# Optimization experiments

Hardware: AMD Instinct MI355X
Metric: run time of the kernel (lower is better)

Reference implementation:

```python
"""One inference step of a hybrid decoder trunk (DEPTH layers) for a prompt group and a sample group sharing the same weights.

Per layer (pre-norm, plain residual adds):
  h = RMSNorm(x); u = h @ w_in  (single combined input projection, columns partitioned among head groups)
    group A (POOL_WIDTH ch, 4 channel groups): causal multi-scale mean pooling over trailing windows 2/4/8/16
        minus the token itself, per-group linear map, per-channel scale
    group B (CONV_CH ch): Conformer conv module: GLU -> causal depthwise conv (width 31) -> LayerNorm over channels
        -> swish; its final pointwise projection is the B-rows of the shared output projection
  x = x + concat(A, B) @ w_out
  x = x + CrossAttn(RMSNorm(x), memory K/V)   (4 heads, 256 memory tokens, memory RMS-normalised)
  x = x + SwiGLU(RMSNorm(x))
Final RMSNorm.

Inputs:
  x_prompt (BATCH, SEQ, D_MODEL)          positions 0..SEQ-1
  x_sample (DEC_BATCH, DEC_SEQ, D_MODEL)  positions PAST_LEN..PAST_LEN+DEC_SEQ-1
  mem_prompt (BATCH, N_MEM, D_MODEL)
  state_pool (DEPTH, DEC_BATCH, POOL_HIST, POOL_WIDTH)   last 15 pooling-input rows
  state_conv (DEPTH, DEC_BATCH, CONV_HIST, CONV_CH)      last 30 depthwise-conv-input rows
  cache_mem_k, cache_mem_v (DEPTH, DEC_BATCH, N_MEM, MEM_HEADS, MEM_HEAD_DIM)
  weights (leading DEPTH axis except g_final)
Outputs (tuple):
  y_prompt (BATCH, SEQ, D_MODEL), y_sample (DEC_BATCH, DEC_SEQ, D_MODEL),
  new_state_pool_prompt (DEPTH, BATCH, POOL_HIST, POOL_WIDTH), new_state_pool_sample (DEPTH, DEC_BATCH, POOL_HIST, POOL_WIDTH),
  new_state_conv_prompt (DEPTH, BATCH, CONV_HIST, CONV_CH), new_state_conv_sample (DEPTH, DEC_BATCH, CONV_HIST, CONV_CH),
  new_cache_mem_k_prompt, new_cache_mem_v_prompt (DEPTH, BATCH, N_MEM, MEM_HEADS, MEM_HEAD_DIM)
"""
import math
import jax, jax.numpy as jnp
from jax import lax

D_MODEL = 1024
BATCH = 8
SEQ = 2048
DEPTH = 1
DEC_BATCH = 128
DEC_SEQ = 1
PAST_LEN = 16384

MIX = D_MODEL
POOL_WIDTH = MIX // 2
POOL_WINDOWS = (2, 4, 8, 16)
POOL_GROUPS = len(POOL_WINDOWS)
POOL_GROUP_W = POOL_WIDTH // POOL_GROUPS
POOL_HIST = max(POOL_WINDOWS) - 1
CONV_CH = MIX - POOL_WIDTH
CONV_K = 31
CONV_HIST = CONV_K - 1
IN_COLS = POOL_WIDTH + 2 * CONV_CH
N_MEM = 256
MEM_HEADS = 4
MEM_HEAD_DIM = D_MODEL // MEM_HEADS
D_FF = -(-8 * D_MODEL // (3 * 256)) * 256
EPS = 1e-6


def rmsnorm(x, g):
    xf = x.astype(jnp.float32)
    y = xf * lax.rsqrt(jnp.mean(xf * xf, axis=-1, keepdims=True) + EPS)
    return (y * g.astype(jnp.float32)).astype(x.dtype)


def pool_mixer(a_ext, start_pos, w_map, b_map, scale):
    B, T, C = a_ext.shape
    L = T - POOL_HIST
    af = a_ext.astype(jnp.float32)
    csum = jnp.concatenate([jnp.zeros((B, 1, C), jnp.float32), jnp.cumsum(af, axis=1)], axis=1)
    pos = start_pos + jnp.arange(L)
    outs = []
    for g, w in enumerate(POOL_WINDOWS):
        sl = slice(g * POOL_GROUP_W, (g + 1) * POOL_GROUP_W)
        cg = csum[..., sl]
        win_sum = cg[:, POOL_HIST + 1:] - cg[:, POOL_HIST + 1 - w: POOL_HIST + 1 - w + L]
        cnt = jnp.minimum(w, pos + 1).astype(jnp.float32)[None, :, None]
        outs.append(win_sum / cnt - af[:, POOL_HIST:, sl])
    d = jnp.concatenate(outs, axis=-1).reshape(B, L, POOL_GROUPS, POOL_GROUP_W)
    y = jnp.einsum('blgc,gcd->blgd', d, w_map.astype(jnp.float32)).reshape(B, L, C)
    y = (y + b_map.astype(jnp.float32)) * scale.astype(jnp.float32)
    return y.astype(a_ext.dtype)


def conv_mixer(g_ext, w_dw, b_dw, ln_g, ln_b):
    y = lax.conv_general_dilated(g_ext, w_dw[:, None, :], window_strides=(1,), padding='VALID',
                                 dimension_numbers=('NWC', 'WIO', 'NWC'), feature_group_count=CONV_CH)
    yf = (y + b_dw).astype(jnp.float32)
    mu = jnp.mean(yf, axis=-1, keepdims=True)
    var = jnp.mean(jnp.square(yf - mu), axis=-1, keepdims=True)
    yn = (yf - mu) * lax.rsqrt(var + EPS) * ln_g.astype(jnp.float32) + ln_b.astype(jnp.float32)
    return jax.nn.silu(yn).astype(g_ext.dtype)


def mem_kv(mem, g_mem, w_k, w_v):
    B = mem.shape[0]
    m = rmsnorm(mem, g_mem)
    k = (m @ w_k).reshape(B, N_MEM, MEM_HEADS, MEM_HEAD_DIM)
    v = (m @ w_v).reshape(B, N_MEM, MEM_HEADS, MEM_HEAD_DIM)
    return k, v


def cross_attn(h, k, v, w_q, w_o):
    B, L, _ = h.shape
    q = (h @ w_q).reshape(B, L, MEM_HEADS, MEM_HEAD_DIM)
    s = jnp.einsum('blhd,bmhd->bhlm', q, k).astype(jnp.float32) / math.sqrt(MEM_HEAD_DIM)
    p = jax.nn.softmax(s, axis=-1).astype(v.dtype)
    o = jnp.einsum('bhlm,bmhd->blhd', p, v).reshape(B, L, D_MODEL)
    return o @ w_o


def layer(x, pool_hist, conv_hist, start_pos, mk, mv, g_mix, w_in, pool_map_w, pool_map_b, pool_scale,
          conv_dw_w, conv_dw_b, conv_ln_g, conv_ln_b, w_out, g_attn, w_q, w_o, g_ffn, w_gate, w_up, w_down):
    h = rmsnorm(x, g_mix)
    u = h @ w_in
    a = u[..., :POOL_WIDTH]
    val = u[..., POOL_WIDTH:POOL_WIDTH + CONV_CH]
    gate = u[..., POOL_WIDTH + CONV_CH:]
    glu = val * jax.nn.sigmoid(gate)
    a_ext = jnp.concatenate([pool_hist, a], axis=1)
    g_ext = jnp.concatenate([conv_hist, glu], axis=1)
    ya = pool_mixer(a_ext, start_pos, pool_map_w, pool_map_b, pool_scale)
    yb = conv_mixer(g_ext, conv_dw_w, conv_dw_b, conv_ln_g, conv_ln_b)
    x = x + jnp.concatenate([ya, yb], axis=-1) @ w_out
    x = x + cross_attn(rmsnorm(x, g_attn), mk, mv, w_q, w_o)
    h = rmsnorm(x, g_ffn)
    x = x + (jax.nn.silu(h @ w_gate) * (h @ w_up)) @ w_down
    return x, a_ext[:, -POOL_HIST:], g_ext[:, -CONV_HIST:]


def setup_inputs(seed: int = 0) -> dict:
    key = jax.random.key(seed)
    ks = jax.random.split(key, 32)
    f32 = jnp.float32

    def nrm(k, shape, scale=1.0):
        return jax.random.normal(k, shape, f32) * scale

    def gain(k, shape):
        return 1.0 + 0.05 * jax.random.normal(k, shape, f32)

    return {
        "x_prompt": nrm(ks[0], (BATCH, SEQ, D_MODEL)),
        "x_sample": nrm(ks[1], (DEC_BATCH, DEC_SEQ, D_MODEL)),
        "mem_prompt": nrm(ks[2], (BATCH, N_MEM, D_MODEL)),
        "state_pool": nrm(ks[3], (DEPTH, DEC_BATCH, POOL_HIST, POOL_WIDTH)),
        "state_conv": nrm(ks[4], (DEPTH, DEC_BATCH, CONV_HIST, CONV_CH), 0.5),
        "cache_mem_k": nrm(ks[5], (DEPTH, DEC_BATCH, N_MEM, MEM_HEADS, MEM_HEAD_DIM)),
        "cache_mem_v": nrm(ks[6], (DEPTH, DEC_BATCH, N_MEM, MEM_HEADS, MEM_HEAD_DIM)),
        "g_mix": gain(ks[7], (DEPTH, D_MODEL)),
        "w_in": nrm(ks[8], (DEPTH, D_MODEL, IN_COLS), D_MODEL ** -0.5),
        "pool_map_w": nrm(ks[9], (DEPTH, POOL_GROUPS, POOL_GROUP_W, POOL_GROUP_W), POOL_GROUP_W ** -0.5),
        "pool_map_b": nrm(ks[10], (DEPTH, POOL_WIDTH), 0.02),
        "pool_scale": gain(ks[11], (DEPTH, POOL_WIDTH)),
        "conv_dw_w": nrm(ks[12], (DEPTH, CONV_K, CONV_CH), CONV_K ** -0.5),
        "conv_dw_b": nrm(ks[13], (DEPTH, CONV_CH), 0.02),
        "conv_ln_g": gain(ks[14], (DEPTH, CONV_CH)),
        "conv_ln_b": nrm(ks[15], (DEPTH, CONV_CH), 0.02),
        "w_out": nrm(ks[16], (DEPTH, MIX, D_MODEL), MIX ** -0.5),
        "g_attn": gain(ks[17], (DEPTH, D_MODEL)),
        "g_mem": gain(ks[18], (DEPTH, D_MODEL)),
        "w_q": nrm(ks[19], (DEPTH, D_MODEL, D_MODEL), D_MODEL ** -0.5),
        "w_k": nrm(ks[20], (DEPTH, D_MODEL, D_MODEL), D_MODEL ** -0.5),
        "w_v": nrm(ks[21], (DEPTH, D_MODEL, D_MODEL), D_MODEL ** -0.5),
        "w_o": nrm(ks[22], (DEPTH, D_MODEL, D_MODEL), D_MODEL ** -0.5),
        "g_ffn": gain(ks[23], (DEPTH, D_MODEL)),
        "w_gate": nrm(ks[24], (DEPTH, D_MODEL, D_FF), D_MODEL ** -0.5),
        "w_up": nrm(ks[25], (DEPTH, D_MODEL, D_FF), D_MODEL ** -0.5),
        "w_down": nrm(ks[26], (DEPTH, D_FF, D_MODEL), D_FF ** -0.5),
        "g_final": gain(ks[27], (D_MODEL,)),
    }


def reference(x_prompt, x_sample, mem_prompt, state_pool, state_conv, cache_mem_k, cache_mem_v,
              g_mix, w_in, pool_map_w, pool_map_b, pool_scale, conv_dw_w, conv_dw_b, conv_ln_g, conv_ln_b,
              w_out, g_attn, g_mem, w_q, w_k, w_v, w_o, g_ffn, w_gate, w_up, w_down, g_final):
    xp, xs = x_prompt, x_sample
    pool_p, pool_s, conv_p, conv_s, mk_p, mv_p = [], [], [], [], [], []
    for l in range(DEPTH):
        shared = (g_mix[l], w_in[l], pool_map_w[l], pool_map_b[l], pool_scale[l], conv_dw_w[l], conv_dw_b[l],
                  conv_ln_g[l], conv_ln_b[l], w_out[l], g_attn[l], w_q[l], w_o[l], g_ffn[l], w_gate[l], w_up[l],
                  w_down[l])
        mk, mv = mem_kv(mem_prompt, g_mem[l], w_k[l], w_v[l])
        zp = jnp.zeros((xp.shape[0], POOL_HIST, POOL_WIDTH), xp.dtype)
        zc = jnp.zeros((xp.shape[0], CONV_HIST, CONV_CH), xp.dtype)
        xp, hp, cp = layer(xp, zp, zc, 0, mk, mv, *shared)
        xs, hs, cs = layer(xs, state_pool[l], state_conv[l], PAST_LEN, cache_mem_k[l], cache_mem_v[l], *shared)
        pool_p.append(hp); pool_s.append(hs); conv_p.append(cp); conv_s.append(cs)
        mk_p.append(mk); mv_p.append(mv)
    y_prompt = rmsnorm(xp, g_final)
    y_sample = rmsnorm(xs, g_final)
    return (y_prompt, y_sample, jnp.stack(pool_p), jnp.stack(pool_s), jnp.stack(conv_p), jnp.stack(conv_s),
            jnp.stack(mk_p), jnp.stack(mv_p))
```

## Files before the change

### kernel.hip

```cpp
#include <hip/hip_runtime.h>
#include <hip/hip_cooperative_groups.h>
#include <cstdio>
#include <cstdint>
namespace cg = cooperative_groups;
namespace pg8 {
#define PG8_LAS __attribute__((address_space(3)))
typedef unsigned short bf16_t;
typedef short bf16x8 __attribute__((ext_vector_type(8)));
typedef float f32x4 __attribute__((ext_vector_type(4)));
typedef unsigned u32x4 __attribute__((ext_vector_type(4)));
constexpr int BM = 256, BK = 64, HALF = 128, HTB = HALF * BK * 2  , STAGE_BYTES = 8 * HTB, NXCD = 8, WGM = 8;

__host__ __device__ __forceinline__ int lds_byte(int r, int c) { const int st = (r >> 4) * 2 + (c >> 5), rr = r & 15, cc = c & 31, ob = rr * 64 + cc * 2; return st * 1024 + (ob ^ (((ob >> 9) & 1) << 5)); }
__host__ __device__ __forceinline__ void stage_rc(int b, int& R, int& C) { const int st = b / 1024, sb = b % 1024, swz = sb ^ (((sb >> 9) & 1) << 5); R = (st >> 1) * 16 + swz / 64; C = (st & 1) * 32 + (swz % 64) / 2; }
__host__ __device__ __forceinline__ int perm32(int rho) { const int n = rho >> 4, i = rho & 15; return 8 * (i >> 2) + 4 * n + (i & 3); }

struct Unit { int pm, pn; };
struct Gemm { const bf16_t* A; const bf16_t* Bt; int M, N, K; };

struct StaticOrder {
    int nM, nN, nwg, G, c;
    __host__ __device__ void init(int M, int N, int G_, int c_) { nM = M / BM; nN = N / BM; nwg = nM * nN; G = G_; c = c_; }
    __host__ __device__ bool next(int i, Unit& u) const {
        const long L = (long)i * G + c; if (L >= nwg) return false;
// ... 42 lines not shown
        }
    }
};
struct EpiKV {
    static constexpr bool PERM = true, AFTER_DRAIN = false;
    float* outK; float* outV; bf16_t* KB;
    __device__ __forceinline__ void operator()(const f32x4 (&acc)[2][2][4][2], const Unit& u, int wr, int wc, int fr, int fq) const {
        const int row0 = u.pm * BM + wr * 64 + fr, cl = wc * 32 + 8 * fq;
#pragma unroll
        for (int ai = 0; ai < 2; ++ai)
#pragma unroll
            for (int m = 0; m < 4; ++m) { const int row = row0 + ai * HALF + m * 16;
#pragma unroll
                for (int bj = 0; bj < 2; ++bj) { const int col = u.pn * 256 + bj * HALF + cl; const f32x4 v0 = acc[ai][bj][m][0], v1 = acc[ai][bj][m][1];
                    if (u.pn < 4) { float* o = outK + (size_t)row * 1024 + col; *(f32x4*)o = v0; *(f32x4*)(o + 4) = v1; *(u32x4*)(KB + (size_t)row * 1024 + col) = pack8(v0, v1); }
                    else { float* o = outV + (size_t)row * 1024 + (col - 1024); *(f32x4*)o = v0; *(f32x4*)(o + 4) = v1; } } }
    }
};
struct EpiPlain {
    static constexpr bool PERM = true, AFTER_DRAIN = false;
    bf16_t* O; int ldc;
    __device__ __forceinline__ void operator()(const f32x4 (&acc)[2][2][4][2], const Unit& u, int wr, int wc, int fr, int fq) const {
        const int row0 = u.pm * BM + wr * 64 + fr, cl = wc * 32 + 8 * fq;
#pragma unroll
        for (int ai = 0; ai < 2; ++ai)
#pragma unroll
            for (int m = 0; m < 4; ++m) { const int row = row0 + ai * HALF + m * 16;
#pragma unroll
                for (int bj = 0; bj < 2; ++bj) { const int col = u.pn * 256 + bj * HALF + cl; *(u32x4*)(O + (size_t)row * ldc + col) = pack8(acc[ai][bj][m][0], acc[ai][bj][m][1]); } }
    }
};
template <bool RES_BF16> struct EpiRes {
    static constexpr bool PERM = true, AFTER_DRAIN = false;
    const void* resid; bf16_t* xb; float* ssq;
    __device__ __forceinline__ void operator()(const f32x4 (&acc)[2][2][4][2], const Unit& u, int wr, int wc, int fr, int fq) const {
        const int row0 = u.pm * BM + wr * 64 + fr, cl = wc * 32 + 8 * fq;
#pragma unroll
        for (int ai = 0; ai < 2; ++ai)
#pragma unroll
            for (int m = 0; m < 4; ++m) { const int row = row0 + ai * HALF + m * 16; float ss = 0.f;
#pragma unroll
                for (int bj = 0; bj < 2; ++bj) { const size_t off = (size_t)row * 1024 + u.pn * 256 + bj * HALF + cl;
                    f32x4 r0, r1;
                    if (RES_BF16) { const u32x4 w = *(const u32x4*)((const bf16_t*)resid + off);
                        r0 = (f32x4){__builtin_bit_cast(float, w.x << 16), __builtin_bit_cast(float, w.x & 0xffff0000u), __builtin_bit_cast(float, w.y << 16), __builtin_bit_cast(float, w.y & 0xffff0000u)};
                        r1 = (f32x4){__builtin_bit_cast(float, w.z << 16), __builtin_bit_cast(float, w.z & 0xffff0000u), __builtin_bit_cast(float, w.w << 16), __builtin_bit_cast(float, w.w & 0xffff0000u)}; }
                    else { r0 = *(const f32x4*)((const float*)resid + off); r1 = *(const f32x4*)((const float*)resid + off + 4); }
                    const f32x4 x0 = r0 + acc[ai][bj][m][0], x1 = r1 + acc[ai][bj][m][1];
                    *(u32x4*)(xb + off) = pack8(x0, x1);
                    ss += ((x0[0] * x0[0] + x0[1] * x0[1]) + (x0[2] * x0[2] + x0[3] * x0[3])) + ((x1[0] * x1[0] + x1[1] * x1[1]) + (x1[2] * x1[2] + x1[3] * x1[3])); }
                ss += __shfl_xor(ss, 16); ss += __shfl_xor(ss, 32);
                if (fq == 0) ssq[(size_t)row * 16 + u.pn * 4 + wc] = ss; }
    }
};
struct EpiQ {
    static constexpr bool PERM = true, AFTER_DRAIN = false;
    const float* ssq; bf16_t* Q; float scale;
    __device__ __forceinline__ void operator()(const f32x4 (&acc)[2][2][4][2], const Unit& u, int wr, int wc, int fr, int fq) const {
        const int row0 = u.pm * BM + wr * 64 + fr, cl = wc * 32 + 8 * fq;
#pragma unroll
        for (int ai = 0; ai < 2; ++ai)
#pragma unroll
            for (int m = 0; m < 4; ++m) { const int row = row0 + ai * HALF + m * 16; const float rs = rstd16(ssq + (size_t)row * 16) * scale;
#pragma unroll
                for (int bj = 0; bj < 2; ++bj) { const size_t off = (size_t)row * 1024 + u.pn * 256 + bj * HALF + cl;
                    *(u32x4*)(Q + off) = pack8(acc[ai][bj][m][0] * rs, acc[ai][bj][m][1] * rs); } }
    }
};
struct EpiGU {
    static constexpr bool PERM = true, AFTER_DRAIN = false;
    const float* ssq; bf16_t* F;
    __device__ __forceinline__ void operator()(const f32x4 (&acc)[2][2][4][2], const Unit& u, int wr, int wc, int fr, int fq) const {
        const int row0 = u.pm * BM + wr * 64 + fr, cl = wc * 32 + 8 * fq;
#pragma unroll
        for (int ai = 0; ai < 2; ++ai)
#pragma unroll
            for (int m = 0; m < 4; ++m) { const int row = row0 + ai * HALF + m * 16; const float rs = rstd16(ssq + (size_t)row * 16);
                f32x4 o0, o1;
#pragma unroll
                for (int j = 0; j < 4; ++j) { const float g0 = acc[ai][0][m][0][j] * rs, g1 = acc[ai][0][m][1][j] * rs;
// ... 165 lines not shown
        for (int i = 0; i < 8; ++i) v[i] = v[i] * gk[k0 + (lane >> 3) + 8 * i]; }
#pragma unroll
    for (int i = 0; i < 8; ++i) { LAS float* d = scr + ((lane >> 3) + 8 * i) * 33 + 4 * (lane & 7); d[0] = v[i].x; d[1] = v[i].y; d[2] = v[i].z; d[3] = v[i].w; }
    LDS_WAIT();
    const int c = lane & 7;
#pragma unroll
    for (int j = 0; j < 4; ++j) { const int n = (lane >> 3) + 8 * j; const LAS float* s = scr + (8 * c) * 33 + n;
        u32x4 o; o.x = pk2(s[0 * 33], s[1 * 33]); o.y = pk2(s[2 * 33], s[3 * 33]); o.z = pk2(s[4 * 33], s[5 * 33]); o.w = pk2(s[6 * 33], s[7 * 33]);
        *(u32x4*)(WT + (size_t)(dst_row0 + n) * K + k0 + 8 * c) = o; }
    LDS_WAIT();
}
__device__ __forceinline__ void rms_load(const float* xrow, int lane, f32x4 (&v)[4]) {
    const f32x4* xr = (const f32x4*)xrow + lane;
#pragma unroll
    for (int j = 0; j < 4; ++j) v[j] = xr[64 * j];
}
__device__ __forceinline__ void rms_finish(const f32x4 (&v)[4], const float* g, bf16* orow, int lane) {
    const f32x4* gr = (const f32x4*)g + lane; float s = 0.f;
#pragma unroll
    for (int j = 0; j < 4; ++j) s += (v[j].x * v[j].x + v[j].y * v[j].y) + (v[j].z * v[j].z + v[j].w * v[j].w);
    const float rstd = 1.0f / sqrtf(wave_sum(s) * (1.0f / DM) + EPS);
    unsigned long long* o8 = (unsigned long long*)orow + lane;
#pragma unroll
    for (int j = 0; j < 4; ++j) { const f32x4 gg = gr[64 * j]; const f32x4 o = v[j] * rstd * gg;
        o8[64 * j] = (unsigned long long)pk2(o.x, o.y) | ((unsigned long long)pk2(o.z, o.w) << 32); }
}

struct Args { const float* in[28]; float* out; unsigned char* ws; int ph_lo, ph_hi; };

__device__ __forceinline__ void p0_prologue(const Args& a, LAS unsigned char* lds, int bid, int G, int tid, int lane, int wave) {
    unsigned char* ws = a.ws;
    LAS float* scr = (LAS float*)(lds + wave * 16384);
    const int gw = bid * 8 + wave, NGW = G * 8;
    constexpr int I_IN = 16 * 48, I_SQ = 16 * 32, I_GU = 16 * 88, I_D = 44 * 32, I_PM = 2 * 4;
    constexpr int NITEMS = I_IN + 5 * I_SQ + 2 * I_GU + I_D + 4 * I_PM;
    for (int it = gw; it < NITEMS; it += NGW) {
        int r = it;
        if (r < I_IN) { const int kb = r / 48, n0 = (r % 48) * 32; int dr;
            if (n0 < 512) dr = n0; else { int j = n0 - 512; int hi = 0; if (j >= 512) { j -= 512; hi = 128; } dr = 512 + (j >> 7) * 256 + hi + (j & 127); }
            transpose_item(a.in[8], 1024, 1536, nullptr, (bf16*)(ws + WS_WIN), dr, scr, 64 * kb, n0, lane); continue; } r -= I_IN;
        if (r < I_SQ) { transpose_item(a.in[20], 1024, 1024, nullptr, (bf16*)(ws + WS_WKV), (r % 32) * 32, scr, 64 * (r / 32), (r % 32) * 32, lane); continue; } r -= I_SQ;
        if (r < I_SQ) { transpose_item(a.in[21], 1024, 1024, nullptr, (bf16*)(ws + WS_WKV), 1024 + (r % 32) * 32, scr, 64 * (r / 32), (r % 32) * 32, lane); continue; } r -= I_SQ;
        if (r < I_SQ) { transpose_item(a.in[16], 1024, 1024, nullptr, (bf16*)(ws + WS_WOUT), (r % 32) * 32, scr, 64 * (r / 32), (r % 32) * 32, lane); continue; } r -= I_SQ;
        if (r < I_SQ) { transpose_item(a.in[19], 1024, 1024, a.in[17], (bf16*)(ws + WS_WQ), (r % 32) * 32, scr, 64 * (r / 32), (r % 32) * 32, lane); continue; } r -= I_SQ;
        if (r < I_SQ) { transpose_item(a.in[22], 1024, 1024, nullptr, (bf16*)(ws + WS_WO), (r % 32) * 32, scr, 64 * (r / 32), (r % 32) * 32, lane); continue; } r -= I_SQ;
        if (r < I_GU) { const int n0 = (r % 88) * 32; transpose_item(a.in[24], 1024, FF, a.in[23], (bf16*)(ws + WS_WGU), (n0 >> 7) * 256 + (n0 & 127), scr, 64 * (r / 88), n0, lane); continue; } r -= I_GU;
        if (r < I_GU) { const int n0 = (r % 88) * 32; transpose_item(a.in[25], 1024, FF, a.in[23], (bf16*)(ws + WS_WGU), (n0 >> 7) * 256 + 128 + (n0 & 127), scr, 64 * (r / 88), n0, lane); continue; } r -= I_GU;
        if (r < I_D) { transpose_item(a.in[26], FF, 1024, nullptr, (bf16*)(ws + WS_WD), (r % 32) * 32, scr, 64 * (r / 32), (r % 32) * 32, lane); continue; } r -= I_D;
        { const int g = r / I_PM, q = r % I_PM; transpose_item(a.in[9] + (size_t)g * 16384, 128, 128, nullptr, (bf16*)(ws + WS_WMAP) + (size_t)g * 16384, (q % 4) * 32, scr, 64 * (q / 4), (q % 4) * 32, lane); }
    }
#define ROW_SRC(m) ((m) < MP ? a.in[0] + (size_t)(m) * DM : ((m) < MALL ? a.in[1] + (size_t)((m) - MP) * DM : a.in[2] + (size_t)((m) - MALL) * DM))
    { f32x4 cur[4], nxt[4]; int m = gw;
      if (m < MALL + MMEM) rms_load(ROW_SRC(m), lane, cur);
      for (; m < MALL + MMEM; m += NGW) { const int mn = m + NGW;
          if (mn < MALL + MMEM) rms_load(ROW_SRC(mn), lane, nxt);
          if (m < MALL) rms_finish(cur, a.in[7], (bf16*)(ws + WS_HB) + (size_t)m * DM, lane);
          else rms_finish(cur, a.in[18], (bf16*)(ws + WS_MB) + (size_t)(m - MALL) * DM, lane);
#pragma unroll
          for (int j = 0; j < 4; ++j) cur[j] = nxt[j]; } }
#undef ROW_SRC
    const float* spool = a.in[3]; const float* sconv = a.in[4]; const float* wdw = a.in[12]; const float* bdw = a.in[13];
    float* HC = (float*)(ws + WS_HC); float* HP = (float*)(ws + WS_HP);
    for (int e2 = bid * 512 + tid; e2 < 2 * NS * 512; e2 += G * 512) {
        const int e = e2 & (NS * 512 - 1), b = e >> 9, ch = e & 511;
        if (e2 < NS * 512) {
            float v[30];
#pragma unroll
            for (int j = 0; j < 30; ++j) v[j] = sconv[(size_t)(b * 30 + j) * 512 + ch];
            float acc = bdw[ch];
#pragma unroll
            for (int j = 0; j < 30; ++j) { acc += wdw[j * 512 + ch] * v[j]; if (j >= 1) a.out[O_CS + (size_t)(b * 30 + j - 1) * 512 + ch] = v[j]; }
            HC[e] = acc;
        } else {
            float v[15];
#pragma unroll
            for (int j = 0; j < 15; ++j) v[j] = spool[(size_t)(b * 15 + j) * 512 + ch];
            const int w = 2 << (ch >> 7); float sacc = 0.f;
#pragma unroll
            for (int j = 0; j < 15; ++j) { if (j >= 1) a.out[O_PS + (size_t)(b * 15 + j - 1) * 512 + ch] = v[j]; if (j >= 16 - w) sacc += v[j]; }
            HP[e] = sacc;
        }
    }
// ... 1 lines not shown

template <bool PAIR, class Fn>
__device__ __forceinline__ void skinny(const bf16* A, const bf16* Bt, int K, int nColBlk, int c, int G, LAS float* red, int tid, const Fn& fn) {
    const int lane = tid & 63, wave = __builtin_amdgcn_readfirstlane(tid >> 6), fr = lane & 15, fq = lane >> 4;
    const int nItems = nColBlk * 4, kw = K >> 3;
    for (int it = c; it < nItems; it += G) {
        const int rb = it & 3, cb = it >> 2;
        const int n0 = PAIR ? ((cb >> 3) * 256 + (cb & 7) * 16) : cb * 16;
        const bf16* ap = A + (size_t)(32 * rb + fr) * K + wave * kw + 8 * fq;
        const bf16* bp = Bt + (size_t)(n0 + fr) * K + wave * kw + 8 * fq;
        f32x4 c00 = {0.f, 0.f, 0.f, 0.f}, c01 = c00, c10 = c00, c11 = c00;
        for (int ks = 0; ks < kw; ks += 32) {
            const bf16x8 b0 = *(const bf16x8*)(bp + ks), a0 = *(const bf16x8*)(ap + ks), a1 = *(const bf16x8*)(ap + (size_t)16 * K + ks);
            c00 = __builtin_amdgcn_mfma_f32_16x16x32_bf16(b0, a0, c00, 0, 0, 0); c01 = __builtin_amdgcn_mfma_f32_16x16x32_bf16(b0, a1, c01, 0, 0, 0);
            if (PAIR) { const bf16x8 b1 = *(const bf16x8*)(bp + (size_t)128 * K + ks);
                c10 = __builtin_amdgcn_mfma_f32_16x16x32_bf16(b1, a0, c10, 0, 0, 0); c11 = __builtin_amdgcn_mfma_f32_16x16x32_bf16(b1, a1, c11, 0, 0, 0); }
        }
        LAS float* rw = red + wave * 1024;
        *(LAS f32x4*)(rw + fr * 16 + 4 * fq) = c00; *(LAS f32x4*)(rw + (16 + fr) * 16 + 4 * fq) = c01;
        if (PAIR) { *(LAS f32x4*)(rw + 512 + fr * 16 + 4 * fq) = c10; *(LAS f32x4*)(rw + 512 + (16 + fr) * 16 + 4 * fq) = c11; }
        __syncthreads();
        float v0 = 0.f, v1 = 0.f;
#pragma unroll
        for (int w = 0; w < 8; ++w) { v0 += red[w * 1024 + tid]; if (PAIR) v1 += red[w * 1024 + 512 + tid]; }
        fn(32 * rb + (tid >> 4), cb * 16 + (tid & 15), cb, v0, v1);
        __syncthreads();
    }
}
__device__ __forceinline__ float red16(float s) { s += __shfl_xor(s, 1); s += __shfl_xor(s, 2); s += __shfl_xor(s, 4); s += __shfl_xor(s, 8); return s; }
__device__ __forceinline__ float rstd_s(const float* p, int row, int ci) {
    const float* q = p + row * 64 + ci; return 1.0f / sqrtf(red16((q[0] + q[16]) + (q[32] + q[48])) * (1.0f / DM) + EPS);
}
struct SkRaw { float* O; int ld; __device__ __forceinline__ void operator()(int row, int col, int, float v0, float) const { O[(size_t)row * ld + col] = v0; } };
template <bool RES_BF16> struct SkRes { const void* resid; bf16* xb; float* ssq;
    __device__ __forceinline__ void operator()(int row, int col, int cb, float v0, float) const {
        const size_t off = (size_t)row * DM + col; const float r = RES_BF16 ? bf2f(((const bf16*)resid)[off]) : ((const float*)resid)[off];
        const float x = r + v0; xb[off] = (bf16)f2bf(x);
        const float ss = red16(x * x); if ((col & 15) == 0) ssq[row * 64 + cb] = ss; } };
struct SkQ { const float* ssq; bf16* Q; __device__ __forceinline__ void operator()(int row, int col, int, float v0, float) const {
        const float rs = rstd_s(ssq, row, col & 15) * QSCALE; Q[(size_t)row * DM + col] = (bf16)f2bf(v0 * rs); } };
struct SkGU { const float* ssq; bf16* F; __device__ __forceinline__ void operator()(int row, int col, int, float v0, float v1) const {
        const float rs = rstd_s(ssq, row, col & 15); const float g = v0 * rs; F[(size_t)row * FF + col] = (bf16)f2bf(g * sigm(g) * (v1 * rs)); } };

constexpr int MX_TG = 0, MX_TA = 46 * 1024, MX_YC = MX_TA + 31 * 1024, MX_D = MX_YC + 16 * 2048, MX_DSTRIDE = 1040, MX_NPIECE = (46 + 31) * 64;
static_assert(MX_D + 16 * MX_DSTRIDE <= 131072, "mixer LDS");
template <int W> __device__ __forceinline__ void pool16(int t0, int tid, LAS unsigned char* lds) {
    float in[16 + W - 1];
#pragma unroll
    for (int i = 0; i < 16 + W - 1; ++i) in[i] = bf2f(*(const LAS bf16*)(lds + MX_TA + (16 - W + i) * 1024 + tid * 2));
#pragma unroll
    for (int r = 0; r < 16; ++r) { float s = 0.f;
#pragma unroll
        for (int j = 0; j < W; ++j) s += in[r + j];
        const int t = t0 + r; const int cnt = (t + 1 < W) ? (t + 1) : W;
        const float d = s / (float)cnt - in[r + W - 1];
        *(LAS bf16*)(lds + MX_D + r * MX_DSTRIDE + tid * 2) = (bf16)f2bf(d); }
}
struct MixP { f32x4 g0, g1, b0, b1; };
__device__ __forceinline__ void mixer_finish(const Args& a, LAS unsigned char* lds, int crow0, int tid, int lane, int wave, const MixP& P) {
    bf16* C = (bf16*)(a.ws + WS_C);
    const LAS float* yc = (const LAS float*)(lds + MX_YC);
    { const f32x4 g0 = P.g0, g1 = P.g1, b0 = P.b0, b1 = P.b1;
#pragma unroll
      for (int i = 0; i < 2; ++i) { const int r = 2 * wave + i;
        const f32x4 y0 = *(const LAS f32x4*)(yc + r * 512 + lane * 8), y1 = *(const LAS f32x4*)(yc + r * 512 + lane * 8 + 4);
        const float mu = wave_sum((y0.x + y0.y) + (y0.z + y0.w) + (y1.x + y1.y) + (y1.z + y1.w)) * (1.0f / 512.0f);
        const f32x4 d0 = y0 - mu, d1 = y1 - mu;
        const float var = wave_sum((d0.x * d0.x + d0.y * d0.y) + (d0.z * d0.z + d0.w * d0.w) + (d1.x * d1.x + d1.y * d1.y) + (d1.z * d1.z + d1.w * d1.w)) * (1.0f / 512.0f);
        const float rs = 1.0f / sqrtf(var + EPS);
        f32x4 n0 = d0 * rs * g0 + b0, n1 = d1 * rs * g1 + b1;
#pragma unroll
        for (int j = 0; j < 4; ++j) { n0[j] = n0[j] * sigm(n0[j]); n1[j] = n1[j] * sigm(n1[j]); }
        u32x4 o; o.x = pk2(n0.x, n0.y); o.y = pk2(n0.z, n0.w); o.z = pk2(n1.x, n1.y); o.w = pk2(n1.z, n1.w);
        *(u32x4*)(C + (size_t)(crow0 + r) * DM + 512 + lane * 8) = o; } }
    { const int g = wave >> 1, nh = wave & 1, fr = lane & 15, fq = lane >> 4;
      const bf16* WT = (const bf16*)(a.ws + WS_WMAP) + (size_t)g * 16384;
      f32x4 acc[4];
#pragma unroll
      for (int nb = 0; nb < 4; ++nb) acc[nb] = (f32x4){0.f, 0.f, 0.f, 0.f};
#pragma unroll
      for (int kc = 0; kc < 4; ++kc) {
          const bf16x8 af = *(const LAS bf16x8*)(lds + MX_D + fr * MX_DSTRIDE + (g * 128 + 32 * kc + 8 * fq) * 2);
#pragma unroll
          for (int nb = 0; nb < 4; ++nb) { const bf16x8 bf = *(const bf16x8*)(WT + (size_t)(64 * nh + 16 * nb + fr) * 128 + 32 * kc + 8 * fq);
              acc[nb] = __builtin_amdgcn_mfma_f32_16x16x32_bf16(bf, af, acc[nb], 0, 0, 0); }
      }
#pragma unroll
      for (int nb = 0; nb < 4; ++nb) { const int ch = g * 128 + 64 * nh + 16 * nb + 4 * fq;
          const f32x4 bm = *(const f32x4*)(a.in[10] + ch), sc = *(const f32x4*)(a.in[11] + ch);
          const f32x4 y = (acc[nb] + bm) * sc; u32x2 o; o.x = pk2(y.x, y.y); o.y = pk2(y.z, y.w);
          *(u32x2*)(C + (size_t)(crow0 + fr) * DM + ch) = o; } }
}
__device__ __forceinline__ void mixer_phase(const Args& a, LAS unsigned char* lds, int bid, int G, int tid, int lane, int wave) {
    const bf16* GLU = (const bf16*)(a.ws + WS_GLU); const bf16* AP = (const bf16*)(a.ws + WS_AP);
    LAS float* yc = (LAS float*)(lds + MX_YC);
    u32x4 pr[10];
#define MX_LOAD(u) do { const int b_ = (u) >> 7, t0_ = ((u) & 127) * 16; _Pragma("unroll") for (int i = 0; i < 10; ++i) { const int p = tid + 512 * i; \
        if (p < MX_NPIECE) { const bool isg = p < 46 * 64; const int q = isg ? p : p - 46 * 64; const int t = t0_ - (isg ? 30 : 15) + (q >> 6); const int tt = t < 0 ? 0 : t; \
            const u32x4 v = *(const u32x4*)((isg ? GLU : AP) + (size_t)(b_ * SEQ + tt) * 512 + (q & 63) * 8); pr[i] = t >= 0 ? v : (u32x4){0u, 0u, 0u, 0u}; } } } while (0)
    int u = bid; bool have = u < 1024;
    if (have) MX_LOAD(u);
    float w[31];
#pragma unroll
    for (int j = 0; j < 31; ++j) w[j] = a.in[12][j * 512 + tid];
    const float bias = a.in[13][tid];
    MixP P;
    P.g0 = *(const f32x4*)(a.in[14] + lane * 8); P.g1 = *(const f32x4*)(a.in[14] + lane * 8 + 4); P.b0 = *(const f32x4*)(a.in[15] + lane * 8); P.b1 = *(const f32x4*)(a.in[15] + lane * 8 + 4);
#define MX_STORE() do { _Pragma("unroll") for (int i = 0; i < 10; ++i) { const int p = tid + 512 * i; if (p < MX_NPIECE) *(LAS u32x4*)(lds + p * 16) = pr[i]; } } while (0)
    if (have) { MX_STORE(); const int un = u + G; if (un < 1024) MX_LOAD(un); }
    while (have) {
        __syncthreads();
        const int b = u >> 7, t0 = (u & 127) * 16;
        { float in[46];
#pragma unroll
          for (int i = 0; i < 46; ++i) in[i] = bf2f(*(const LAS bf16*)(lds + MX_TG + i * 1024 + tid * 2));
#pragma unroll
          for (int r = 0; r < 16; ++r) { float acc = bias;
#pragma unroll
              for (int j = 0; j < 31; ++j) acc += w[j] * in[r + j];
              yc[r * 512 + tid] = acc; } }
        { const int g = tid >> 7;
          if (g == 0) pool16<2>(t0, tid, lds); else if (g == 1) pool16<4>(t0, tid, lds); else if (g == 2) pool16<8>(t0, tid, lds); else pool16<16>(t0, tid, lds); }
        __syncthreads();
        const int un = u + G; const bool hn = un < 1024;
// ... 214 lines not shown
    XcdBarrier bar; bar.bar = (unsigned*)(ws + WS_CTL) + CW_BAR; bar.x = 0; bar.st = nullptr;
    if (hi - lo > 1) bar = xcd_barrier_post((unsigned*)(ws + WS_CTL) + CW_BAR, MISC + 8);
    if (lo < 0) grid.sync();
#define IN(k) (lo <= (k) && (k) < hi)
#define SEAM(k) do { if (lo <= (k) && (k) + 1 < hi) xcd_barrier(bar); } while (0)
    bf16* HB = (bf16*)(ws + WS_HB); bf16* C = (bf16*)(ws + WS_C); bf16* X3B = (bf16*)(ws + WS_X1); bf16* X1B = (bf16*)(ws + WS_X1B); bf16* Qb = (bf16*)(ws + WS_Q);
    bf16* Ob = (bf16*)(ws + WS_O); bf16* X2B = (bf16*)(ws + WS_X2B); bf16* Fb = (bf16*)(ws + WS_F);
    float* SSQ1 = (float*)(ws + WS_SSQ1); float* SSQ2 = (float*)(ws + WS_SSQ2); float* SSQ3 = (float*)(ws + WS_SSQ3);
    float* SSQ1S = (float*)(ws + WS_SSQS); float* SSQ2S = SSQ1S + NS * 64; float* SSQ3S = SSQ2S + NS * 64;
    LAS float* red = (LAS float*)lds;

    if (IN(0)) { p0_prologue(a, lds, bid, G, tid, lane, wave); }
    SEAM(0);
    if (IN(1)) {
        { pg8::Gemm g{HB, (const bf16*)(ws + WS_WIN), MP, 1536, 1024}; pg8::StaticOrder S; S.init(MP, 1536, G, bid);
          pg8::EpiIn E{(bf16*)(ws + WS_AP), (bf16*)(ws + WS_GLU), a.out + O_PP, a.out + O_CP};
          pg8::gemm_phase<pg8::EpiIn, pg8::StaticOrder, true, true>(lds, g, S, E); }
        { pg8::Gemm g{(const bf16*)(ws + WS_MB), (const bf16*)(ws + WS_WKV), MMEM, 2048, 1024}; pg8::StaticOrder S; S.init(MMEM, 2048, G, (bid + G - (128 % G)) % G);
          pg8::EpiKV E{a.out + O_MK, a.out + O_MV, (bf16*)(ws + WS_KB)};
          pg8::gemm_phase<pg8::EpiKV, pg8::StaticOrder, true, true>(lds, g, S, E); }
        { pg8::Gemm g{(const bf16*)(ws + WS_WKV) + (size_t)1024 * 1024, (const bf16*)(ws + WS_MB), 1024, MMEM, 1024}; pg8::StaticOrder S; S.init(1024, MMEM, G, (bid + G - (192 % G)) % G);
          pg8::EpiPlain E{(bf16*)(ws + WS_VT), 2048};
          pg8::gemm_phase<pg8::EpiPlain, pg8::StaticOrder, true, true>(lds, g, S, E); }
        __syncthreads();
        { SkRaw f{(float*)(ws + WS_US), 1536}; const int ge = G > 32 ? 32 : G, cc = (bid + G - (224 % G)) % G; if (cc < ge) skinny<false>(HB + (size_t)MP * DM, (const bf16*)(ws + WS_WIN), 1024, 96, cc, ge, red, tid, f); }
    }
    SEAM(1);
    if (IN(2)) {
        mixer_phase(a, lds, bid, G, tid, lane, wave);
    }
    SEAM(2);
    if (IN(3)) {
        { pg8::Gemm g{C, (const bf16*)(ws + WS_WOUT), MP, 1024, 1024}; pg8::StaticOrder S; S.init(MP, 1024, G, bid);
          pg8::EpiRes<false> E{a.in[0], X1B, SSQ1};
          pg8::gemm_phase<pg8::EpiRes<false>, pg8::StaticOrder, false, true>(lds, g, S, E); }
        __syncthreads();
        { SkRes<false> f{a.in[1], X1B + (size_t)MP * DM, SSQ1S}; skinny<false>(C + (size_t)MP * DM, (const bf16*)(ws + WS_WOUT), 1024, 64, bid, G, red, tid, f); }
    }
    SEAM(3);
    if (IN(4)) {
        { pg8::Gemm g{X1B, (const bf16*)(ws + WS_WQ), MP, 1024, 1024}; pg8::StaticOrder S; S.init(MP, 1024, G, bid);
          pg8::EpiQ E{SSQ1, Qb, QSCALE};
          pg8::gemm_phase<pg8::EpiQ, pg8::StaticOrder, false, true>(lds, g, S, E); }
        __syncthreads();
        { SkQ f{SSQ1S, Qb + (size_t)MP * DM}; skinny<false>(X1B + (size_t)MP * DM, (const bf16*)(ws + WS_WQ), 1024, 64, bid, G, red, tid, f); }
    }
    SEAM(4);
    if (IN(5)) {
        for (int u = bid; u < 512; u += G) attn_prompt_unit(a, lds, u, tid, lane, wave);
        __syncthreads();
        for (int it = bid; it < 256; it += G) attn_sample_item(a, lds, it, tid, lane, wave);
    }
    SEAM(5);
    if (IN(6)) {
        { pg8::Gemm g{Ob, (const bf16*)(ws + WS_WO), MP, 1024, 1024}; pg8::StaticOrder S; S.init(MP, 1024, G, bid);
          pg8::EpiRes<true> E{X1B, X2B, SSQ2};
          pg8::gemm_phase<pg8::EpiRes<true>, pg8::StaticOrder, false, true>(lds, g, S, E); }
        __syncthreads();
        { SkRes<true> f{X1B + (size_t)MP * DM, X2B + (size_t)MP * DM, SSQ2S}; skinny<false>(Ob + (size_t)MP * DM, (const bf16*)(ws + WS_WO), 1024, 64, bid, G, red, tid, f); }
    }
    SEAM(6);
    if (IN(7)) {
        { pg8::Gemm g{X2B, (const bf16*)(ws + WS_WGU), MP, FF2, 1024}; pg8::StaticOrder S; S.init(MP, FF2, G, bid);
          pg8::EpiGU E{SSQ2, Fb};
          pg8::gemm_phase<pg8::EpiGU, pg8::StaticOrder, true, true>(lds, g, S, E); }
        __syncthreads();
        { SkGU f{SSQ2S, Fb + (size_t)MP * FF}; const int half = G >= 2 ? G / 2 : 1;
          if (bid >= G - half) skinny<true>(X2B + (size_t)MP * DM, (const bf16*)(ws + WS_WGU), 1024, 176, bid - (G - half), half, red, tid, f); }
    }
    SEAM(7);
    if (IN(8)) {
        { pg8::Gemm g{Fb, (const bf16*)(ws + WS_WD), MP, 1024, FF}; pg8::StaticOrder S; S.init(MP, 1024, G, bid);
          pg8::EpiRes<true> E{X2B, X3B, SSQ3};
          pg8::gemm_phase<pg8::EpiRes<true>, pg8::StaticOrder, false, true>(lds, g, S, E); }
        __syncthreads();
        { SkRes<true> f{X2B + (size_t)MP * DM, X3B + (size_t)MP * DM, SSQ3S}; skinny<false>(Fb + (size_t)MP * FF, (const bf16*)(ws + WS_WD), FF, 64, bid, G, red, tid, f); }
    }
    SEAM(8);
    if (IN(9)) {
        const int gw = bid * 8 + wave, NGW = G * 8;
        const f32x4* gf = (const f32x4*)a.in[27] + lane;
        for (int m = gw; m < MALL; m += NGW) {
            float* yrow; float ssum;
            if (m < MP) { yrow = a.out + O_Y + (size_t)m * DM; const float v = (lane < 16) ? SSQ3[(size_t)m * 16 + lane] : 0.f; ssum = wave_sum(v); }
            else { yrow = a.out + O_YS + (size_t)(m - MP) * DM; ssum = wave_sum(SSQ3S[(m - MP) * 64 + lane]); }
            const float rstd = 1.0f / sqrtf(ssum * (1.0f / DM) + EPS);
            const u32x2* xr = (const u32x2*)(X3B + (size_t)m * DM) + lane; f32x4* yr = (f32x4*)yrow + lane;
#pragma unroll
            for (int j = 0; j < 4; ++j) { const u32x2 w = xr[64 * j];
                const f32x4 v = {__builtin_bit_cast(float, w.x << 16), __builtin_bit_cast(float, w.x & 0xffff0000u), __builtin_bit_cast(float, w.y << 16), __builtin_bit_cast(float, w.y & 0xffff0000u)};
                yr[64 * j] = v * rstd * gf[64 * j]; }
        }
    }
#undef IN
#undef SEAM
}

#ifndef MK_MULTI
#define MK_MULTI 0
#endif
extern "C" void kernel_launch(void* const* d_in, const int* in_sizes, int n_in, void* d_out, int out_size, void* d_ws, size_t ws_size, hipStream_t stream) {
    static int grid = 0;
    if (grid == 0) {
        if (n_in != 28 || ws_size < WS_END) { fprintf(stderr, "kernel_launch: unexpected n_in %d / ws_size %zu\n", n_in, ws_size); grid = -1; return; }
        int dev = 0, cus = 0, per_cu = 0;
        (void)hipGetDevice(&dev); (void)hipDeviceGetAttribute(&cus, hipDeviceAttributeMultiprocessorCount, dev);
        if (hipFuncSetAttribute((const void*)fwd_kernel, hipFuncAttributeMaxDynamicSharedMemorySize, LDS_BYTES) != hipSuccess) { fprintf(stderr, "kernel_launch: hipFuncSetAttribute failed\n"); grid = -1; return; }
        if (hipOccupancyMaxActiveBlocksPerMultiprocessor(&per_cu, (const void*)fwd_kernel, 512, LDS_BYTES) != hipSuccess || per_cu < 1) { fprintf(stderr, "kernel_launch: occupancy query says %d\n", per_cu); per_cu = 1; }
        (void)hipGetLastError();
// ... 17 lines not shown
```

Before: 787.2 us.

## Fold pooling group map and scale into output projection weights

The per-group 128x128 pooling map and per-channel scale are folded algebraically into the A-rows of the transposed output projection during the prologue, computed with MFMA. The pooling bias times scale becomes a bias vector, built with atomics and added in the residual epilogue. The mixer now writes the raw pooled values straight out, which removes its per-tile MFMA map. The cost is extra prologue work to build the fused weights and bias. It also adds one more bf16 rounding of the fused weights and depends on the atomic bias buffer being zeroed.

Measured after the change: 765.7 us. 2.7% less time.

```diff
diff --git a/kernel.hip b/kernel.hip
--- a/kernel.hip
+++ b/kernel.hip
@@ -98,7 +98,7 @@
 };
 template <bool RES_BF16> struct EpiRes {
     static constexpr bool PERM = true, AFTER_DRAIN = false;
-    const void* resid; bf16_t* xb; float* ssq;
+    const void* resid; bf16_t* xb; float* ssq; const float* bias;
     __device__ __forceinline__ void operator()(const f32x4 (&acc)[2][2][4][2], const Unit& u, int wr, int wc, int fr, int fq) const {
         const int row0 = u.pm * BM + wr * 64 + fr, cl = wc * 32 + 8 * fq;
 #pragma unroll
@@ -111,7 +111,7 @@
                     if (RES_BF16) { const u32x4 w = *(const u32x4*)((const bf16_t*)resid + off);
                         r0 = (f32x4){__builtin_bit_cast(float, w.x << 16), __builtin_bit_cast(float, w.x & 0xffff0000u), __builtin_bit_cast(float, w.y << 16), __builtin_bit_cast(float, w.y & 0xffff0000u)};
                         r1 = (f32x4){__builtin_bit_cast(float, w.z << 16), __builtin_bit_cast(float, w.z & 0xffff0000u), __builtin_bit_cast(float, w.w << 16), __builtin_bit_cast(float, w.w & 0xffff0000u)}; }
-                    else { r0 = *(const f32x4*)((const float*)resid + off); r1 = *(const f32x4*)((const float*)resid + off + 4); }
+                    else { const int col = u.pn * 256 + bj * HALF + cl; r0 = *(const f32x4*)((const float*)resid + off) + *(const f32x4*)(bias + col); r1 = *(const f32x4*)((const float*)resid + off + 4) + *(const f32x4*)(bias + col + 4); }
                     const f32x4 x0 = r0 + acc[ai][bj][m][0], x1 = r1 + acc[ai][bj][m][1];
                     *(u32x4*)(xb + off) = pack8(x0, x1);
                     ss += ((x0[0] * x0[0] + x0[1] * x0[1]) + (x0[2] * x0[2] + x0[3] * x0[3])) + ((x1[0] * x1[0] + x1[1] * x1[1]) + (x1[2] * x1[2] + x1[3] * x1[3])); }
@@ -343,8 +343,8 @@
     unsigned char* ws = a.ws;
     LAS float* scr = (LAS float*)(lds + wave * 16384);
     const int gw = bid * 8 + wave, NGW = G * 8;
-    constexpr int I_IN = 16 * 48, I_SQ = 16 * 32, I_GU = 16 * 88, I_D = 44 * 32, I_PM = 2 * 4;
-    constexpr int NITEMS = I_IN + 5 * I_SQ + 2 * I_GU + I_D + 4 * I_PM;
+    constexpr int I_IN = 16 * 48, I_SQ = 16 * 32, I_GU = 16 * 88, I_D = 44 * 32, I_WP = 2048, I_CB = 256;
+    constexpr int NITEMS = I_IN + 5 * I_SQ + 2 * I_GU + I_D + I_WP + I_CB;
     for (int it = gw; it < NITEMS; it += NGW) {
         int r = it;
         if (r < I_IN) { const int kb = r / 48, n0 = (r % 48) * 32; int dr;
@@ -352,13 +352,33 @@
             transpose_item(a.in[8], 1024, 1536, nullptr, (bf16*)(ws + WS_WIN), dr, scr, 64 * kb, n0, lane); continue; } r -= I_IN;
         if (r < I_SQ) { transpose_item(a.in[20], 1024, 1024, nullptr, (bf16*)(ws + WS_WKV), (r % 32) * 32, scr, 64 * (r / 32), (r % 32) * 32, lane); continue; } r -= I_SQ;
         if (r < I_SQ) { transpose_item(a.in[21], 1024, 1024, nullptr, (bf16*)(ws + WS_WKV), 1024 + (r % 32) * 32, scr, 64 * (r / 32), (r % 32) * 32, lane); continue; } r -= I_SQ;
-        if (r < I_SQ) { transpose_item(a.in[16], 1024, 1024, nullptr, (bf16*)(ws + WS_WOUT), (r % 32) * 32, scr, 64 * (r / 32), (r % 32) * 32, lane); continue; } r -= I_SQ;
+        if (r < I_SQ) { if (r >= I_SQ / 2) transpose_item(a.in[16], 1024, 1024, nullptr, (bf16*)(ws + WS_WOUT), (r % 32) * 32, scr, 64 * (r / 32), (r % 32) * 32, lane); continue; } r -= I_SQ;
         if (r < I_SQ) { transpose_item(a.in[19], 1024, 1024, a.in[17], (bf16*)(ws + WS_WQ), (r % 32) * 32, scr, 64 * (r / 32), (r % 32) * 32, lane); continue; } r -= I_SQ;
         if (r < I_SQ) { transpose_item(a.in[22], 1024, 1024, nullptr, (bf16*)(ws + WS_WO), (r % 32) * 32, scr, 64 * (r / 32), (r % 32) * 32, lane); continue; } r -= I_SQ;
         if (r < I_GU) { const int n0 = (r % 88) * 32; transpose_item(a.in[24], 1024, FF, a.in[23], (bf16*)(ws + WS_WGU), (n0 >> 7) * 256 + (n0 & 127), scr, 64 * (r / 88), n0, lane); continue; } r -= I_GU;
         if (r < I_GU) { const int n0 = (r % 88) * 32; transpose_item(a.in[25], 1024, FF, a.in[23], (bf16*)(ws + WS_WGU), (n0 >> 7) * 256 + 128 + (n0 & 127), scr, 64 * (r / 88), n0, lane); continue; } r -= I_GU;
         if (r < I_D) { transpose_item(a.in[26], FF, 1024, nullptr, (bf16*)(ws + WS_WD), (r % 32) * 32, scr, 64 * (r / 32), (r % 32) * 32, lane); continue; } r -= I_D;
-        { const int g = r / I_PM, q = r % I_PM; transpose_item(a.in[9] + (size_t)g * 16384, 128, 128, nullptr, (bf16*)(ws + WS_WMAP) + (size_t)g * 16384, (q % 4) * 32, scr, 64 * (q / 4), (q % 4) * 32, lane); }
+if (r < I_WP) {
+            const int g = r >> 9, n0 = ((r >> 3) & 63) * 16, c0 = (r & 7) * 16, fr = lane & 15, fq = lane >> 4;
+            const float* Wout = a.in[16]; const float* Wm = a.in[9] + (size_t)g * 16384; const float* sc = a.in[11] + g * 128;
+            f32x4 acc = {0.f, 0.f, 0.f, 0.f};
+#pragma unroll
+            for (int ks = 0; ks < 4; ++ks) { float av[8];
+#pragma unroll
+                for (int e = 0; e < 8; ++e) av[e] = Wout[(size_t)(g * 128 + 32 * ks + 8 * fq + e) * 1024 + n0 + fr];
+                const f32x4 m0 = *(const f32x4*)(Wm + (c0 + fr) * 128 + 32 * ks + 8 * fq) * *(const f32x4*)(sc + 32 * ks + 8 * fq), m1 = *(const f32x4*)(Wm + (c0 + fr) * 128 + 32 * ks + 8 * fq + 4) * *(const f32x4*)(sc + 32 * ks + 8 * fq + 4);
+                u32x4 aw, bw; aw.x = pk2(av[0], av[1]); aw.y = pk2(av[2], av[3]); aw.z = pk2(av[4], av[5]); aw.w = pk2(av[6], av[7]);
+                bw.x = pk2(m0.x, m0.y); bw.y = pk2(m0.z, m0.w); bw.z = pk2(m1.x, m1.y); bw.w = pk2(m1.z, m1.w);
+                acc = __builtin_amdgcn_mfma_f32_16x16x32_bf16(__builtin_bit_cast(bf16x8, aw), __builtin_bit_cast(bf16x8, bw), acc, 0, 0, 0); }
+            bf16* WT = (bf16*)(ws + WS_WOUT);
+#pragma unroll
+            for (int jj = 0; jj < 4; ++jj) WT[(size_t)(n0 + 4 * fq + jj) * 1024 + g * 128 + c0 + fr] = (bf16)f2bf(acc[jj]);
+            continue; } r -= I_WP;
+        {
+            const int nb = r & 15, cb = r >> 4; const float* Wout = a.in[16]; float part = 0.f;
+#pragma unroll
+            for (int e = 0; e < 32; ++e) { const int ch = 32 * cb + e; part += (a.in[10][ch] * a.in[11][ch]) * Wout[(size_t)ch * 1024 + 64 * nb + lane]; }
+            atomicAdd((float*)(ws + WS_CTL + 512 * 1024) + 64 * nb + lane, part); }
     }
 #define ROW_SRC(m) ((m) < MP ? a.in[0] + (size_t)(m) * DM : ((m) < MALL ? a.in[1] + (size_t)((m) - MP) * DM : a.in[2] + (size_t)((m) - MALL) * DM))
     { f32x4 cur[4], nxt[4]; int m = gw;
@@ -426,9 +446,9 @@
     const float* q = p + row * 64 + ci; return 1.0f / sqrtf(red16((q[0] + q[16]) + (q[32] + q[48])) * (1.0f / DM) + EPS);
 }
 struct SkRaw { float* O; int ld; __device__ __forceinline__ void operator()(int row, int col, int, float v0, float) const { O[(size_t)row * ld + col] = v0; } };
-template <bool RES_BF16> struct SkRes { const void* resid; bf16* xb; float* ssq;
+template <bool RES_BF16> struct SkRes { const void* resid; bf16* xb; float* ssq; const float* bias;
     __device__ __forceinline__ void operator()(int row, int col, int cb, float v0, float) const {
-        const size_t off = (size_t)row * DM + col; const float r = RES_BF16 ? bf2f(((const bf16*)resid)[off]) : ((const float*)resid)[off];
+        const size_t off = (size_t)row * DM + col; const float r = RES_BF16 ? bf2f(((const bf16*)resid)[off]) : ((const float*)resid)[off] + bias[col];
         const float x = r + v0; xb[off] = (bf16)f2bf(x);
         const float ss = red16(x * x); if ((col & 15) == 0) ssq[row * 64 + cb] = ss; } };
 struct SkQ { const float* ssq; bf16* Q; __device__ __forceinline__ void operator()(int row, int col, int, float v0, float) const {
@@ -436,7 +456,7 @@
 struct SkGU { const float* ssq; bf16* F; __device__ __forceinline__ void operator()(int row, int col, int, float v0, float v1) const {
         const float rs = rstd_s(ssq, row, col & 15); const float g = v0 * rs; F[(size_t)row * FF + col] = (bf16)f2bf(g * sigm(g) * (v1 * rs)); } };
 
-constexpr int MX_TG = 0, MX_TA = 46 * 1024, MX_YC = MX_TA + 31 * 1024, MX_D = MX_YC + 16 * 2048, MX_DSTRIDE = 1040, MX_NPIECE = (46 + 31) * 64;
+constexpr int MX_TG = 0, MX_TA = 46 * 1024, MX_YC = MX_TA + 31 * 1024, MX_D = MX_YC + 16 * 2048, MX_DSTRIDE = 1024, MX_NPIECE = (46 + 31) * 64;
 static_assert(MX_D + 16 * MX_DSTRIDE <= 131072, "mixer LDS");
 template <int W> __device__ __forceinline__ void pool16(int t0, int tid, LAS unsigned char* lds) {
     float in[16 + W - 1];
@@ -467,23 +487,8 @@
         for (int j = 0; j < 4; ++j) { n0[j] = n0[j] * sigm(n0[j]); n1[j] = n1[j] * sigm(n1[j]); }
         u32x4 o; o.x = pk2(n0.x, n0.y); o.y = pk2(n0.z, n0.w); o.z = pk2(n1.x, n1.y); o.w = pk2(n1.z, n1.w);
         *(u32x4*)(C + (size_t)(crow0 + r) * DM + 512 + lane * 8) = o; } }
-    { const int g = wave >> 1, nh = wave & 1, fr = lane & 15, fq = lane >> 4;
-      const bf16* WT = (const bf16*)(a.ws + WS_WMAP) + (size_t)g * 16384;
-      f32x4 acc[4];
-#pragma unroll
-      for (int nb = 0; nb < 4; ++nb) acc[nb] = (f32x4){0.f, 0.f, 0.f, 0.f};
-#pragma unroll
-      for (int kc = 0; kc < 4; ++kc) {
-          const bf16x8 af = *(const LAS bf16x8*)(lds + MX_D + fr * MX_DSTRIDE + (g * 128 + 32 * kc + 8 * fq) * 2);
-#pragma unroll
-          for (int nb = 0; nb < 4; ++nb) { const bf16x8 bf = *(const bf16x8*)(WT + (size_t)(64 * nh + 16 * nb + fr) * 128 + 32 * kc + 8 * fq);
-              acc[nb] = __builtin_amdgcn_mfma_f32_16x16x32_bf16(bf, af, acc[nb], 0, 0, 0); }
-      }
-#pragma unroll
-      for (int nb = 0; nb < 4; ++nb) { const int ch = g * 128 + 64 * nh + 16 * nb + 4 * fq;
-          const f32x4 bm = *(const f32x4*)(a.in[10] + ch), sc = *(const f32x4*)(a.in[11] + ch);
-          const f32x4 y = (acc[nb] + bm) * sc; u32x2 o; o.x = pk2(y.x, y.y); o.y = pk2(y.z, y.w);
-          *(u32x2*)(C + (size_t)(crow0 + fr) * DM + ch) = o; } }
+#pragma unroll
+    for (int i = 0; i < 2; ++i) { const int r = 2 * wave + i; *(u32x4*)(C + (size_t)(crow0 + r) * DM + lane * 8) = *(const LAS u32x4*)(lds + MX_D + r * MX_DSTRIDE + lane * 16); }
 }
 __device__ __forceinline__ void mixer_phase(const Args& a, LAS unsigned char* lds, int bid, int G, int tid, int lane, int wave) {
     const bf16* GLU = (const bf16*)(a.ws + WS_GLU); const bf16* AP = (const bf16*)(a.ws + WS_AP);
@@ -764,10 +769,10 @@
     SEAM(2);
     if (IN(3)) {
         { pg8::Gemm g{C, (const bf16*)(ws + WS_WOUT), MP, 1024, 1024}; pg8::StaticOrder S; S.init(MP, 1024, G, bid);
-          pg8::EpiRes<false> E{a.in[0], X1B, SSQ1};
+          pg8::EpiRes<false> E{a.in[0], X1B, SSQ1, (const float*)(ws + WS_CTL + 512 * 1024)};
           pg8::gemm_phase<pg8::EpiRes<false>, pg8::StaticOrder, false, true>(lds, g, S, E); }
         __syncthreads();
-        { SkRes<false> f{a.in[1], X1B + (size_t)MP * DM, SSQ1S}; skinny<false>(C + (size_t)MP * DM, (const bf16*)(ws + WS_WOUT), 1024, 64, bid, G, red, tid, f); }
+        { SkRes<false> f{a.in[1], X1B + (size_t)MP * DM, SSQ1S, (const float*)(ws + WS_CTL + 512 * 1024)}; skinny<false>(C + (size_t)MP * DM, (const bf16*)(ws + WS_WOUT), 1024, 64, bid, G, red, tid, f); }
     }
     SEAM(3);
     if (IN(4)) {
@@ -786,10 +791,10 @@
     SEAM(5);
     if (IN(6)) {
         { pg8::Gemm g{Ob, (const bf16*)(ws + WS_WO), MP, 1024, 1024}; pg8::StaticOrder S; S.init(MP, 1024, G, bid);
-          pg8::EpiRes<true> E{X1B, X2B, SSQ2};
+          pg8::EpiRes<true> E{X1B, X2B, SSQ2, nullptr};
           pg8::gemm_phase<pg8::EpiRes<true>, pg8::StaticOrder, false, true>(lds, g, S, E); }
         __syncthreads();
-        { SkRes<true> f{X1B + (size_t)MP * DM, X2B + (size_t)MP * DM, SSQ2S}; skinny<false>(Ob + (size_t)MP * DM, (const bf16*)(ws + WS_WO), 1024, 64, bid, G, red, tid, f); }
+        { SkRes<true> f{X1B + (size_t)MP * DM, X2B + (size_t)MP * DM, SSQ2S, nullptr}; skinny<false>(Ob + (size_t)MP * DM, (const bf16*)(ws + WS_WO), 1024, 64, bid, G, red, tid, f); }
     }
     SEAM(6);
     if (IN(7)) {
@@ -803,10 +808,10 @@
     SEAM(7);
     if (IN(8)) {
         { pg8::Gemm g{Fb, (const bf16*)(ws + WS_WD), MP, 1024, FF}; pg8::StaticOrder S; S.init(MP, 1024, G, bid);
-          pg8::EpiRes<true> E{X2B, X3B, SSQ3};
+          pg8::EpiRes<true> E{X2B, X3B, SSQ3, nullptr};
           pg8::gemm_phase<pg8::EpiRes<true>, pg8::StaticOrder, false, true>(lds, g, S, E); }
         __syncthreads();
-        { SkRes<true> f{X2B + (size_t)MP * DM, X3B + (size_t)MP * DM, SSQ3S}; skinny<false>(Fb + (size_t)MP * FF, (const bf16*)(ws + WS_WD), FF, 64, bid, G, red, tid, f); }
+        { SkRes<true> f{X2B + (size_t)MP * DM, X3B + (size_t)MP * DM, SSQ3S, nullptr}; skinny<false>(Fb + (size_t)MP * FF, (const bf16*)(ws + WS_WD), FF, 64, bid, G, red, tid, f); }
     }
     SEAM(8);
     if (IN(9)) {
```
